# Kernel tuning notes

Measured on AMD Instinct MI355X. Metric: run time of the kernel, lower is better.

The kernel has to match this reference:

```python
"""Hybrid streaming-encoder residual block (1 layer).

Input  x: (BATCH, SEQ, D_MODEL) float32.  Output: (BATCH, SEQ, D_MODEL).
Layer:
  h   = RMSNorm_pre(x)
  P   = h @ w_in   (single combined projection; columns split among
                    attention q/k/v, RWKV-7 r/k/v + low-rank w/a/g, branch gates)
  yA  = chunk-band attention (own chunk + 8 previous chunks, per-head learned
        bias on clipped relative distance)
  yB  = RWKV-7 time mixing (token shift, data-dependent decay, vector-valued
        in-context rate, generalised delta-rule state update, lax.scan over time)
  m   = sigmoid(gA) * (yA @ proj_a) + sigmoid(gB) * (yB @ proj_b)
  x   = x + RMSNorm_post(m @ w_out)
  x   = x + RMSNorm_post2(relu(RMSNorm_pre2(x) @ w_up)^2 @ w_down)
All parameters carry a leading DEPTH axis (one slice per layer).
"""
import jax, jax.numpy as jnp
from jax import lax

D_MODEL = 1024
BATCH = 2
SEQ = 8192
DEPTH = 1

CHUNK = 64
BAND_PREV = 8
BAND = (BAND_PREV + 1) * CHUNK
REL_CLIP = 256
N_REL = REL_CLIP + CHUNK

W_A = D_MODEL // 2
HEAD_A = 64
H_A = W_A // HEAD_A
W_B = D_MODEL // 2
HEAD_B = 64
H_B = W_B // HEAD_B
DECAY_LORA = 64
A_LORA = 64
GATE_LORA = 128
D_FF = 4 * D_MODEL

ATT_COLS = 3 * W_A
RWKV_COLS = 3 * W_B + DECAY_LORA + A_LORA + GATE_LORA
GATE_COLS = 2 * D_MODEL
IN_COLS = ATT_COLS + RWKV_COLS + GATE_COLS

RMS_EPS = 1e-6
GN_EPS = HEAD_B * 1e-5
NEG_INF = -1e30


def rms_norm(x, g):
    xf = x.astype(jnp.float32)
    y = xf * lax.rsqrt(jnp.mean(xf * xf, axis=-1, keepdims=True) + RMS_EPS)
    return (y * g.astype(jnp.float32)).astype(x.dtype)


def chunk_band_attention(q, k, v, rel_bias):
    b, s, h, d = q.shape
    nc = s // CHUNK
    qc = q.reshape(b, nc, CHUNK, h, d)
    pad = ((0, 0), (BAND_PREV * CHUNK, 0), (0, 0), (0, 0))
    kp = jnp.pad(k, pad).reshape(b, nc + BAND_PREV, CHUNK, h, d)
    vp = jnp.pad(v, pad).reshape(b, nc + BAND_PREV, CHUNK, h, d)
    kb = jnp.concatenate([kp[:, o:o + nc] for o in range(BAND_PREV + 1)], axis=2)
    vb = jnp.concatenate([vp[:, o:o + nc] for o in range(BAND_PREV + 1)], axis=2)
    scores = jnp.einsum('bnqhd,bnkhd->bnhqk', qc, kb).astype(jnp.float32) * (d ** -0.5)
    qi = jnp.arange(CHUNK)[:, None]
    kj = jnp.arange(BAND)[None, :]
    dist = qi + BAND_PREV * CHUNK - kj
    idx = jnp.clip(dist, -(CHUNK - 1), REL_CLIP) + (CHUNK - 1)
    bias = rel_bias.astype(jnp.float32)[:, idx]
    valid = (jnp.arange(nc)[:, None] - BAND_PREV + kj // CHUNK) >= 0
    scores = jnp.where(valid[None, :, None, None, :], scores + bias[None, None], NEG_INF)
    p = jax.nn.softmax(scores, axis=-1)
    out = jnp.einsum('bnhqk,bnkhd->bnqhd', p.astype(vb.dtype), vb)
    return out.reshape(b, s, h * d)


def rwkv7_time_mix(p, shift_mu, w0, w2, a0, a2, g2, k_k, k_a, r_k, ln_x_w, ln_x_b):
    b, s, _ = p.shape
    prev = jnp.pad(p, ((0, 0), (1, 0), (0, 0)))[:, :-1]
    p = p + (prev - p) * shift_mu
    splits = [W_B, 2 * W_B, 3 * W_B, 3 * W_B + DECAY_LORA, 3 * W_B + DECAY_LORA + A_LORA]
    r, k, v, cw, ca, cg = jnp.split(p, splits, axis=-1)
    w_log = -jax.nn.softplus(-(w0 + jnp.tanh(cw) @ w2)) - 0.5
    decay = jnp.exp(-jnp.exp(w_log.astype(jnp.float32)))
    a = jax.nn.sigmoid(a0 + ca @ a2)
    g = jax.nn.sigmoid(cg) @ g2

    def heads(t):
        return t.reshape(b, s, H_B, HEAD_B).astype(jnp.float32)

    kk = heads(k * k_k)
    kk = kk / jnp.maximum(jnp.sqrt(jnp.sum(kk * kk, axis=-1, keepdims=True)), 1e-12)
    k = k * (1.0 + (a - 1.0) * k_a)
    r_h, k_h, v_h, a_h, w_h = heads(r), heads(k), heads(v), heads(a), heads(decay)

    def step(state, inp):
        r_t, w_t, k_t, v_t, aa_t, bb_t = inp
        sa = jnp.einsum('bhij,bhj->bhi', state, aa_t)
        state = (state * w_t[:, :, None, :] + sa[..., None] * bb_t[:, :, None, :]
                 + v_t[..., None] * k_t[:, :, None, :])
        y = jnp.einsum('bhij,bhj->bhi', state, r_t)
        return state, y

    xs = tuple(jnp.moveaxis(t, 1, 0) for t in (r_h, w_h, k_h, v_h, -kk, kk * a_h))
    init = jnp.zeros((b, H_B, HEAD_B, HEAD_B), jnp.float32)
    _, ys = lax.scan(step, init, xs)
    y = jnp.moveaxis(ys, 0, 1)
    mu = jnp.mean(y, axis=-1, keepdims=True)
    var = jnp.mean(jnp.square(y - mu), axis=-1, keepdims=True)
    yn = (y - mu) * lax.rsqrt(var + GN_EPS)
    gn_w = ln_x_w.reshape(H_B, HEAD_B).astype(jnp.float32)
    gn_b = ln_x_b.reshape(H_B, HEAD_B).astype(jnp.float32)
    yn = yn * gn_w + gn_b
    bonus = jnp.sum(r_h * k_h * r_k.astype(jnp.float32), axis=-1, keepdims=True) * v_h
    out = (yn + bonus) * heads(g)
    return out.reshape(b, s, W_B).astype(p.dtype)


def setup_inputs(seed: int = 0) -> dict:
    key = jax.random.key(seed)
    ks = jax.random.split(key, 24)
    L = DEPTH

    def nrm(k, shape, scale):
        return jax.random.normal(k, shape, jnp.float32) * scale

    return {
        "x": nrm(ks[0], (BATCH, SEQ, D_MODEL), 1.0),
        "pre_mix_g": 1.0 + nrm(ks[1], (L, D_MODEL), 0.05),
        "w_in": nrm(ks[2], (L, D_MODEL, IN_COLS), D_MODEL ** -0.5),
        "gate_bias": nrm(ks[3], (L, GATE_COLS), 0.1),
        "rel_bias": nrm(ks[4], (L, H_A, N_REL), 0.5),
        "shift_mu": jax.random.uniform(ks[5], (L, RWKV_COLS), jnp.float32),
        "w0": jax.random.uniform(ks[6], (L, W_B), jnp.float32, -5.0, 0.5),
        "w2": nrm(ks[7], (L, DECAY_LORA, W_B), 0.1),
        "a0": nrm(ks[8], (L, W_B), 0.1),
        "a2": nrm(ks[9], (L, A_LORA, W_B), A_LORA ** -0.5),
        "g2": nrm(ks[10], (L, GATE_LORA, W_B), GATE_LORA ** -0.5),
        "k_k": 0.85 + nrm(ks[11], (L, W_B), 0.05),
        "k_a": 1.0 + nrm(ks[12], (L, W_B), 0.05),
        "r_k": nrm(ks[13], (L, H_B, HEAD_B), 0.1),
        "ln_x_w": 1.0 + nrm(ks[14], (L, W_B), 0.05),
        "ln_x_b": nrm(ks[15], (L, W_B), 0.05),
        "proj_a": nrm(ks[16], (L, W_A, D_MODEL), W_A ** -0.5),
        "proj_b": nrm(ks[17], (L, W_B, D_MODEL), W_B ** -0.5),
        "w_out": nrm(ks[18], (L, D_MODEL, D_MODEL), D_MODEL ** -0.5),
        "post_mix_g": 1.0 + nrm(ks[19], (L, D_MODEL), 0.05),
        "pre_ffn_g": 1.0 + nrm(ks[20], (L, D_MODEL), 0.05),
        "w_up": nrm(ks[21], (L, D_MODEL, D_FF), D_MODEL ** -0.5),
        "w_down": nrm(ks[22], (L, D_FF, D_MODEL), D_FF ** -0.5),
        "post_ffn_g": 1.0 + nrm(ks[23], (L, D_MODEL), 0.05),
    }


def reference(x, pre_mix_g, w_in, gate_bias, rel_bias, shift_mu, w0, w2, a0, a2, g2,
              k_k, k_a, r_k, ln_x_w, ln_x_b, proj_a, proj_b, w_out, post_mix_g,
              pre_ffn_g, w_up, w_down, post_ffn_g):
    b, s, _ = x.shape
    for l in range(DEPTH):
        h = rms_norm(x, pre_mix_g[l])
        proj = h @ w_in[l]
        p_att = proj[..., :ATT_COLS]
        p_rwkv = proj[..., ATT_COLS:ATT_COLS + RWKV_COLS]
        p_gate = proj[..., ATT_COLS + RWKV_COLS:] + gate_bias[l]

        q, k, v = jnp.split(p_att, 3, axis=-1)
        shp = (b, s, H_A, HEAD_A)
        y_a = chunk_band_attention(q.reshape(shp), k.reshape(shp), v.reshape(shp), rel_bias[l])
        y_b = rwkv7_time_mix(p_rwkv, shift_mu[l], w0[l], w2[l], a0[l], a2[l], g2[l],
                             k_k[l], k_a[l], r_k[l], ln_x_w[l], ln_x_b[l])

        gate_a = jax.nn.sigmoid(p_gate[..., :D_MODEL])
        gate_b = jax.nn.sigmoid(p_gate[..., D_MODEL:])
        merged = gate_a * (y_a @ proj_a[l]) + gate_b * (y_b @ proj_b[l])
        x = x + rms_norm(merged @ w_out[l], post_mix_g[l])

        hf = rms_norm(x, pre_ffn_g[l])
        u = jnp.square(jax.nn.relu(hf @ w_up[l])) @ w_down[l]
        x = x + rms_norm(u, post_ffn_g[l])
    return x
```

## Files before the change

### kernel.hip

```cpp
#include <hip/hip_runtime.h>
#include <hip/hip_cooperative_groups.h>
#include <cstdio>
#include <cstdint>
namespace cg = cooperative_groups;
namespace pg8 {
#define PG8_LAS __attribute__((address_space(3)))
typedef unsigned short bf16_t;
typedef short bf16x8 __attribute__((ext_vector_type(8)));
typedef float f32x4 __attribute__((ext_vector_type(4)));
typedef unsigned u32x4 __attribute__((ext_vector_type(4)));
constexpr int BM = 256, BK = 64, HALF = 128, HTB = HALF * BK * 2  , STAGE_BYTES = 8 * HTB, NXCD = 8, WGM = 8;

__host__ __device__ __forceinline__ int lds_byte(int r, int c) { const int st = (r >> 4) * 2 + (c >> 5), rr = r & 15, cc = c & 31, ob = rr * 64 + cc * 2; return st * 1024 + (ob ^ (((ob >> 9) & 1) << 5)); }
__host__ __device__ __forceinline__ void stage_rc(int b, int& R, int& C) { const int st = b / 1024, sb = b % 1024, swz = sb ^ (((sb >> 9) & 1) << 5); R = (st >> 1) * 16 + swz / 64; C = (st & 1) * 32 + (swz % 64) / 2; }
__host__ __device__ __forceinline__ int perm32(int rho) { const int n = rho >> 4, i = rho & 15; return 8 * (i >> 2) + 4 * n + (i & 3); }

struct Unit { int pm, pn; };
struct Gemm { const bf16_t* A; const bf16_t* Bt; int M, N, K; };

struct StaticOrder {
    int nM, nN, nwg, G, c;
    __host__ __device__ void init(int M, int N, int G_, int c_) { nM = M / BM; nN = N / BM; nwg = nM * nN; G = G_; c = c_; }
    __host__ __device__ bool next(int i, Unit& u) const {
        const long L = (long)i * G + c; if (L >= nwg) return false;
// ... 128 lines not shown
            const char* a3 = a2 + kstep; const char* b3 = b2 + kstep;
            if (last && has_next) S.a_ready(nxt);
            if constexpr (SP2) {
            PG8_LDB(B0, 0, 0); PG8_LDB(B1, 0, 1); PG8_SCHED; PG8_LDA(At, 0, 0); PG8_STAGE(PG8_SA(1, 1), a1 + hstep, voffA);
            PG8_WAIT_V(8); PG8_WAIT_L(0); PG8_BAR; PG8_MMA(0, 0, At, B0); PG8_MMA(0, 1, At, B1); PG8_BAR; PG8_SCHED;
            PG8_LDA(At, 0, 1); PG8_STAGE(PG8_SB(0, 0), b2, voffB); PG8_STAGE(PG8_SB(0, 1), b2 + hstep, voffB); PG8_STAGE(PG8_SA(0, 0), a2, voffA);
            PG8_WAIT_V(8); PG8_WAIT_L(0); PG8_BAR; PG8_MMA(1, 0, At, B0); PG8_MMA(1, 1, At, B1); PG8_BAR; PG8_SCHED;
            PG8_LDB(B0, 1, 0); PG8_LDB(B1, 1, 1); PG8_SCHED; PG8_LDA(At, 1, 0); PG8_STAGE(PG8_SA(0, 1), a2 + hstep, voffA);
            PG8_WAIT_V(8); PG8_WAIT_L(0); PG8_BAR; PG8_MMA(0, 0, At, B0); PG8_MMA(0, 1, At, B1); PG8_BAR; PG8_SCHED;
            PG8_LDA(At, 1, 1); PG8_STAGE(PG8_SB(1, 0), b3, voffB); PG8_STAGE(PG8_SB(1, 1), b3 + hstep, voffB); PG8_STAGE(PG8_SA(1, 0), a3, voffA);
            PG8_WAIT_V(8); PG8_WAIT_L(0); PG8_BAR; PG8_MMA(1, 0, At, B0); PG8_MMA(1, 1, At, B1); PG8_BAR; PG8_SCHED;
            } else {
            PG8_LDB(B0, 0, 0); PG8_SCHED; PG8_LDA(At, 0, 0); PG8_STAGE(PG8_SA(1, 1), a1 + hstep, voffA);
            PG8_WAIT_L(8); PG8_BAR; PG8_WAIT_L(0); PG8_MMA(0, 0, At, B0); PG8_BAR; PG8_SCHED;
            PG8_LDB(B1, 0, 1); PG8_STAGE(PG8_SB(0, 0), b2, voffB);
            PG8_BAR; PG8_WAIT_L(0); PG8_MMA(0, 1, At, B1); PG8_BAR;
            PG8_LDA(At, 0, 1); PG8_STAGE(PG8_SA(0, 0), a2, voffA);
            PG8_BAR; PG8_WAIT_L(0); PG8_MMA(1, 0, At, B0); PG8_BAR; PG8_SCHED;
            PG8_STAGE(PG8_SB(0, 1), b2 + hstep, voffB);
            PG8_WAIT_V(6); PG8_BAR; PG8_MMA(1, 1, At, B1); PG8_BAR;
            PG8_LDB(B0, 1, 0); PG8_SCHED; PG8_LDA(At, 1, 0); PG8_STAGE(PG8_SA(0, 1), a2 + hstep, voffA);
            PG8_WAIT_L(8); PG8_BAR; PG8_WAIT_L(0); PG8_MMA(0, 0, At, B0); PG8_BAR; PG8_SCHED;
            PG8_LDB(B1, 1, 1); PG8_STAGE(PG8_SB(1, 0), b3, voffB);
            PG8_BAR; PG8_WAIT_L(0); PG8_MMA(0, 1, At, B1); PG8_BAR;
            PG8_LDA(At, 1, 1); PG8_STAGE(PG8_SA(1, 0), a3, voffA);
            PG8_BAR; PG8_WAIT_L(0); PG8_MMA(1, 0, At, B0); PG8_BAR; PG8_SCHED;
            PG8_STAGE(PG8_SB(1, 1), b3 + hstep, voffB);
            PG8_WAIT_V(6); PG8_BAR; PG8_MMA(1, 1, At, B1); PG8_BAR;
            }
        }
        if constexpr (ALIGN_EPI) { if (wr == 0) PG8_BAR; }
        if constexpr (!Epi::AFTER_DRAIN) { E(acc, cur, wr, wc, fr, fq); S.done(cur); }
        if (!has_next) break;
#pragma unroll
        for (int a = 0; a < 2; ++a)
#pragma unroll
            for (int b = 0; b < 2; ++b)
#pragma unroll
                for (int m = 0; m < 4; ++m)
#pragma unroll
                    for (int n = 0; n < 2; ++n) acc[a][b][m][n] = (f32x4){0.f, 0.f, 0.f, 0.f};
        cur = nxt; cA = nA; cB = nB; ++ui;
        if constexpr (ALIGN_EPI) { if (wr == 1) PG8_BAR; }
    }
    PG8_WAIT_V(0);
    if constexpr (!ALIGN_EPI) { if (wr == 0) PG8_BAR; }
    PG8_BAR;
    if constexpr (Epi::AFTER_DRAIN) { E.fused(acc, cur, wr, wc, fr, fq, lds, wid, lane); S.done(cur); }
#undef PG8_SA
#undef PG8_SB
#undef PG8_STAGE
#undef PG8_LDA
#undef PG8_LDB
#undef PG8_MMA
#undef PG8_WAIT_V
#undef PG8_WAIT_L
#undef PG8_BAR
#undef PG8_SCHED
}
}

#ifndef PG8_SP2
#define PG8_SP2 true
#endif
#ifndef PG8_ALIGN
#define PG8_ALIGN true
#endif

#define DI __device__ __forceinline__
#define LAS __attribute__((address_space(3)))
typedef unsigned short bf16;
typedef float f32x4 __attribute__((ext_vector_type(4)));
typedef float f32x16 __attribute__((ext_vector_type(16)));
typedef short bf16x8 __attribute__((ext_vector_type(8)));
typedef unsigned u32x4 __attribute__((ext_vector_type(4)));
typedef unsigned u32x2 __attribute__((ext_vector_type(2)));
using pg8::cvt_pk_bf16; using pg8::bflo; using pg8::bfhi; using pg8::sigmoidf_;

constexpr int SEQ = 8192, NB = 2, M = NB * SEQ, D = 1024, FF = 4096;
constexpr int NWAVES = 8, NTHR = 512;
constexpr int LDS_BYTES = 136 * 1024;
constexpr int MISC_OFF = 128 * 1024;
constexpr float RMS_EPS = 1e-6f, GN_EPS = 64e-5f;
#ifndef SEQ_SCAN
#define SEQ_SCAN 0
#endif

constexpr size_t KiB = 1024, MiB = 1u << 20;
constexpr size_t W_A = 1 * MiB;
constexpr size_t W_V = W_A + 2816 * 1024 * 2;
constexpr size_t W_G = W_V + 512 * 1024 * 2;
constexpr size_t W_PA = W_G + 2048 * 1024 * 2;
constexpr size_t W_PB = W_PA + 1 * MiB;
constexpr size_t W_O = W_PB + 1 * MiB;
constexpr size_t W_UP = W_O + 2 * MiB;
constexpr size_t W_DN = W_UP + 8 * MiB;
constexpr size_t W_L2 = W_DN + 8 * MiB;
constexpr size_t W_LA = W_L2 + 64 * KiB;
constexpr size_t W_LG = W_LA + 64 * KiB;
constexpr size_t WS_XN = 32 * MiB;
constexpr size_t WS_Q = 64 * MiB, WS_K = 80 * MiB, WS_VT = 96 * MiB;
constexpr size_t WS_AA = 112 * MiB, WS_BB = 128 * MiB, WS_K2 = 144 * MiB, WS_WR = 160 * MiB;
constexpr size_t WS_WW = 176 * MiB;
constexpr size_t WS_VV = 208 * MiB, WS_GG = 224 * MiB;
constexpr size_t WS_SC = 240 * MiB;
constexpr size_t WS_SCH = WS_K;
constexpr size_t WS_YB = WS_VT;
constexpr size_t WS_G = 112 * MiB;
constexpr size_t WS_TMP = 176 * MiB;
constexpr size_t WS_MG = 208 * MiB;
constexpr size_t WS_Z = 32 * MiB;
constexpr size_t WS_HF = 96 * MiB;
constexpr size_t WS_H = 128 * MiB;
static_assert(W_LG + 128 * KiB <= WS_XN, "weights fit below XN");
constexpr size_t O_MT = 0, O_SL = 16 * MiB, O_YI = 32 * MiB, O_YL = 48 * MiB;

struct Params { const float* in[24]; float* out; unsigned char* ws; };
enum { I_X = 0, I_PREG, I_WIN, I_GBIAS, I_RELB, I_MU, I_W0, I_W2, I_A0, I_A2, I_G2, I_KK, I_KA, I_RK, I_LNW, I_LNB, I_PA, I_PB, I_WO, I_POSTG, I_PREF, I_WUP, I_WDN, I_POSTF };

DI float wave_sum(float v) {
#pragma unroll
    for (int o = 1; o < 64; o <<= 1) v += __shfl_xor(v, o);
    return v;
}
DI float quad_sum(float x) {
    x += __builtin_bit_cast(float, __builtin_amdgcn_update_dpp(0, __builtin_bit_cast(int, x), 0xB1, 0xF, 0xF, true));
    x += __builtin_bit_cast(float, __builtin_amdgcn_update_dpp(0, __builtin_bit_cast(int, x), 0x4E, 0xF, 0xF, true));
    return x;
}
DI float row16_sum(float x) {
    x += __shfl_xor(x, 1); x += __shfl_xor(x, 2); x += __shfl_xor(x, 4); x += __shfl_xor(x, 8);
    return x;
}

DI void p0_transpose_item(const float* W, int K, int ldw, int src_c0, int ncols, bf16* WT, int dst_r0, LAS float* scr, int item, int lane) {
    const int nblk = ncols / 32, kb = item / nblk, nb = item % nblk, k0 = 64 * kb, n0 = 32 * nb;
#pragma unroll 8
    for (int i = 0; i < 32; ++i) { const int kk = 2 * i + (lane >> 5); scr[kk * 33 + (lane & 31)] = W[(size_t)(k0 + kk) * ldw + src_c0 + n0 + (lane & 31)]; }
    asm volatile("s_waitcnt lgkmcnt(0)" ::: "memory");
    const int c = lane & 7;
#pragma unroll
    for (int j = 0; j < 4; ++j) { const int n = (lane >> 3) + 8 * j; const LAS float* s = scr + (8 * c) * 33 + n;
        u32x4 o; o.x = cvt_pk_bf16(s[0 * 33], s[1 * 33]); o.y = cvt_pk_bf16(s[2 * 33], s[3 * 33]); o.z = cvt_pk_bf16(s[4 * 33], s[5 * 33]); o.w = cvt_pk_bf16(s[6 * 33], s[7 * 33]);
        *(u32x4*)(WT + (size_t)(dst_r0 + n0 + n) * K + k0 + 8 * c) = o; }
    asm volatile("s_waitcnt lgkmcnt(0)" ::: "memory");
}
DI void rms_row_to_bf16(const float* xrow, const float* g, bf16* orow, int lane) {
    const f32x4* xr = (const f32x4*)xrow + lane; const f32x4* gr = (const f32x4*)g + lane;
    f32x4 v[4]; float s = 0.f;
#pragma unroll
    for (int j = 0; j < 4; ++j) { v[j] = xr[64 * j]; s += (v[j].x * v[j].x + v[j].y * v[j].y) + (v[j].z * v[j].z + v[j].w * v[j].w); }
    const float rs = rsqrtf(wave_sum(s) * (1.f / D) + RMS_EPS);
    u32x2* o8 = (u32x2*)orow + lane;
#pragma unroll
    for (int j = 0; j < 4; ++j) { const f32x4 gg = gr[64 * j]; u32x2 w; w.x = cvt_pk_bf16(v[j].x * rs * gg.x, v[j].y * rs * gg.y); w.y = cvt_pk_bf16(v[j].z * rs * gg.z, v[j].w * rs * gg.w); o8[64 * j] = w; }
}
DI void phase0(const Params& p, LAS unsigned char* lds, int wave, int lane) {
    LAS float* scr = (LAS float*)(lds + wave * 16384);
    unsigned char* ws = p.ws;
    const int gw = blockIdx.x * NWAVES + wave, NGW = gridDim.x * NWAVES;
    constexpr int IT_QK = 16 * 32, IT_V = 16 * 16, IT_R = 16 * 56, IT_G = 16 * 64, IT_PA = 8 * 32, IT_PB = 8 * 32, IT_O = 16 * 32, IT_UP = 16 * 128, IT_DN = 64 * 32, IT_L2 = 16, IT_LA = 16, IT_LG = 2 * 16;
    constexpr int NITEMS = IT_QK + IT_V + IT_R + IT_G + IT_PA + IT_PB + IT_O + IT_UP + IT_DN + IT_L2 + IT_LA + IT_LG;
    for (int it = gw; it < NITEMS; it += NGW) {
        int r = it;
        if (r < IT_QK) { p0_transpose_item(p.in[I_WIN], 1024, 5376, 0, 1024, (bf16*)(ws + W_A), 0, scr, r, lane); continue; } r -= IT_QK;
        if (r < IT_V) { p0_transpose_item(p.in[I_WIN], 1024, 5376, 1024, 512, (bf16*)(ws + W_V), 0, scr, r, lane); continue; } r -= IT_V;
        if (r < IT_R) { p0_transpose_item(p.in[I_WIN], 1024, 5376, 1536, 1792, (bf16*)(ws + W_A), 1024, scr, r, lane); continue; } r -= IT_R;
        if (r < IT_G) { p0_transpose_item(p.in[I_WIN], 1024, 5376, 3328, 2048, (bf16*)(ws + W_G), 0, scr, r, lane); continue; } r -= IT_G;
        if (r < IT_PA) { p0_transpose_item(p.in[I_PA], 512, 1024, 0, 1024, (bf16*)(ws + W_PA), 0, scr, r, lane); continue; } r -= IT_PA;
        if (r < IT_PB) { p0_transpose_item(p.in[I_PB], 512, 1024, 0, 1024, (bf16*)(ws + W_PB), 0, scr, r, lane); continue; } r -= IT_PB;
        if (r < IT_O) { p0_transpose_item(p.in[I_WO], 1024, 1024, 0, 1024, (bf16*)(ws + W_O), 0, scr, r, lane); continue; } r -= IT_O;
        if (r < IT_UP) { p0_transpose_item(p.in[I_WUP], 1024, 4096, 0, 4096, (bf16*)(ws + W_UP), 0, scr, r, lane); continue; } r -= IT_UP;
        if (r < IT_DN) { p0_transpose_item(p.in[I_WDN], 4096, 1024, 0, 1024, (bf16*)(ws + W_DN), 0, scr, r, lane); continue; } r -= IT_DN;
        if (r < IT_L2) { p0_transpose_item(p.in[I_W2], 64, 512, 0, 512, (bf16*)(ws + W_L2), 0, scr, r, lane); continue; } r -= IT_L2;
        if (r < IT_LA) { p0_transpose_item(p.in[I_A2], 64, 512, 0, 512, (bf16*)(ws + W_LA), 0, scr, r, lane); continue; } r -= IT_LA;
        p0_transpose_item(p.in[I_G2], 128, 512, 0, 512, (bf16*)(ws + W_LG), 0, scr, r, lane);
    }
    bf16* XN = (bf16*)(ws + WS_XN);
    for (int m = gw; m < M; m += NGW) rms_row_to_bf16(p.in[I_X] + (size_t)m * D, p.in[I_PREG], XN + (size_t)m * D, lane);
}

DI float tanhf_(float x) { const float e = __expf(-2.f * fabsf(x)); const float t = (1.f - e) / (1.f + e); return x < 0.f ? -t : t; }
DI void phase2(const Params& p, LAS unsigned char* lds, int wave, int lane) {
    unsigned char* ws = p.ws;
    const bf16* Rraw = (const bf16*)p.out;
    const float* mu = p.in[I_MU];
    constexpr int APITCH = 264;
    LAS bf16* At = (LAS bf16*)lds;
    const bf16* w2t = (const bf16*)(ws + W_L2); const bf16* a2t = (const bf16*)(ws + W_LA); const bf16* g2t = (const bf16*)(ws + W_LG);
    bf16* AA = (bf16*)(ws + WS_AA); bf16* BB = (bf16*)(ws + WS_BB); bf16* K2 = (bf16*)(ws + WS_K2); bf16* WR = (bf16*)(ws + WS_WR);
    float* WW = (float*)(ws + WS_WW); bf16* VV = (bf16*)(ws + WS_VV); bf16* GG = (bf16*)(ws + WS_GG); float* SC = (float*)(ws + WS_SC);
    const int tid = wave * 64 + lane, h = wave, c = lane & 15, q = lane >> 4;
    for (int tt = blockIdx.x; tt < M / 16; tt += gridDim.x) {
        const int m0 = tt * 16;
        __syncthreads();
#pragma unroll
        for (int i = 0; i < 8; ++i) {
            const int e = tid + NTHR * i, tk = e >> 8, ci = e & 255, m = m0 + tk, col = 1536 + ci;
            const float cur = bflo((unsigned)Rraw[(size_t)m * 1792 + col]);
            const float prv = (m & (SEQ - 1)) ? bflo((unsigned)Rraw[(size_t)(m - 1) * 1792 + col]) : 0.f;
            float x = cur + (prv - cur) * mu[col];
            if (ci < 64) x = tanhf_(x); else if (ci >= 128) x = sigmoidf_(x);
            At[tk * APITCH + ci] = (bf16)(cvt_pk_bf16(x, 0.f) & 0xffffu);
        }
        __syncthreads();
        f32x4 accw[4], acca[4], accg[4];
#pragma unroll
        for (int nt = 0; nt < 4; ++nt) { accw[nt] = (f32x4){0.f, 0.f, 0.f, 0.f}; acca[nt] = accw[nt]; accg[nt] = accw[nt]; }
        const LAS bf16* arow = At + (lane & 15) * APITCH + 8 * q;
#pragma unroll
        for (int ks = 0; ks < 2; ++ks) {
            const bf16x8 aw = *(const LAS bf16x8*)(arow + 32 * ks), aa_ = *(const LAS bf16x8*)(arow + 64 + 32 * ks);
#pragma unroll
            for (int nt = 0; nt < 4; ++nt) {
                const size_t wrow = (size_t)(h * 64 + 16 * nt + c);
                const bf16x8 bw = *(const bf16x8*)(w2t + wrow * 64 + 32 * ks + 8 * q), ba = *(const bf16x8*)(a2t + wrow * 64 + 32 * ks + 8 * q);
                accw[nt] = __builtin_amdgcn_mfma_f32_16x16x32_bf16(aw, bw, accw[nt], 0, 0, 0);
// ... 121 lines not shown
DI void scan_local(int chunk, const unsigned char* ws, unsigned char* ob, int lane) {
    const bf16* AA = (const bf16*)(ws + WS_AA); const bf16* BB = (const bf16*)(ws + WS_BB); const bf16* K2 = (const bf16*)(ws + WS_K2); const bf16* WR = (const bf16*)(ws + WS_WR);
    const float* WW = (const float*)(ws + WS_WW); const bf16* VV = (const bf16*)(ws + WS_VV); const float* SC = (const float*)(ws + WS_SC);
    const int bh = chunk >> 7, b = bh >> 3, h = bh & 7, cc = chunk & 127;
    const int l4 = lane & 3, rg = lane >> 2;
    const size_t m0 = (size_t)b * SEQ + 64 * cc;
    const int colb = h * 64 + 16 * l4;
    float s[4][16];
#pragma unroll
    for (int rr = 0; rr < 4; ++rr)
#pragma unroll
        for (int jj = 0; jj < 16; ++jj) s[rr][jj] = (TYPE == 0 && (16 * l4 + jj == 4 * rg + rr)) ? 1.f : 0.f;
    bf16* Yo = (bf16*)(ob + (TYPE == 0 ? O_YI : O_YL)) + (size_t)chunk * 4096;
    u32x4 raa0, raa1, rbb0, rbb1, rk20 = {0, 0, 0, 0}, rk21 = {0, 0, 0, 0}, rwr0, rwr1; f32x4 rw0, rw1, rw2, rw3, rsc; u32x2 rv = {0, 0};
    const unsigned off0 = (unsigned)((m0 * 512 + colb) * 2), voff0 = (unsigned)((m0 * 512 + h * 64 + 4 * rg) * 2), soff0 = (unsigned)((m0 * 8 + h) * 16);
#define SCAN_LOAD1(tt) do { const unsigned o_ = off0 + (unsigned)(tt) * 1024u; \
        raa0 = *(const u32x4*)((const char*)AA + o_); raa1 = *(const u32x4*)((const char*)AA + o_ + 16); rwr0 = *(const u32x4*)((const char*)WR + o_); rwr1 = *(const u32x4*)((const char*)WR + o_ + 16); \
        rsc = *(const f32x4*)((const char*)SC + soff0 + (unsigned)(tt) * 128u); \
        if (TYPE == 1) { rv = *(const u32x2*)((const char*)VV + voff0 + (unsigned)(tt) * 1024u); } } while (0)
#define SCAN_LOAD2(tt) do { const unsigned o_ = off0 + (unsigned)(tt) * 1024u; \
        rbb0 = *(const u32x4*)((const char*)BB + o_); rbb1 = *(const u32x4*)((const char*)BB + o_ + 16); \
        if (TYPE == 1) { rk20 = *(const u32x4*)((const char*)K2 + o_); rk21 = *(const u32x4*)((const char*)K2 + o_ + 16); } } while (0)
#define SCAN_LOAD3(tt) do { const unsigned o_ = 2u * (off0 + (unsigned)(tt) * 1024u); \
        rw0 = *(const f32x4*)((const char*)WW + o_); rw1 = *(const f32x4*)((const char*)WW + o_ + 16); rw2 = *(const f32x4*)((const char*)WW + o_ + 32); rw3 = *(const f32x4*)((const char*)WW + o_ + 48); } while (0)
    SCAN_LOAD1(0); SCAN_LOAD2(0); SCAN_LOAD3(0);
    for (int t = 0; t < 64; ++t) {
        const int mn = t < 63 ? t + 1 : 63;
        float aa[16], wr[16];
#pragma unroll
        for (int e = 0; e < 4; ++e) { aa[2 * e] = bflo(raa0[e]); aa[2 * e + 1] = bfhi(raa0[e]); aa[8 + 2 * e] = bflo(raa1[e]); aa[8 + 2 * e + 1] = bfhi(raa1[e]);
                                      wr[2 * e] = bflo(rwr0[e]); wr[2 * e + 1] = bfhi(rwr0[e]); wr[8 + 2 * e] = bflo(rwr1[e]); wr[8 + 2 * e + 1] = bfhi(rwr1[e]); }
        const float br = rsc.x, kr = rsc.y;
        float vr[4] = {0.f, 0.f, 0.f, 0.f};
        if (TYPE == 1) { vr[0] = bflo(rv.x); vr[1] = bfhi(rv.x); vr[2] = bflo(rv.y); vr[3] = bfhi(rv.y); }
        __builtin_amdgcn_sched_barrier(0);
        SCAN_LOAD1(mn);
        __builtin_amdgcn_sched_barrier(0);
        float sa[4], yv[4];
#pragma unroll
        for (int rr = 0; rr < 4; ++rr) {
            float p1 = 0.f, p1b = 0.f, p2 = 0.f, p2b = 0.f;
#pragma unroll
            for (int jj = 0; jj < 16; jj += 2) { p1 = fmaf(s[rr][jj], aa[jj], p1); p1b = fmaf(s[rr][jj + 1], aa[jj + 1], p1b); p2 = fmaf(s[rr][jj], wr[jj], p2); p2b = fmaf(s[rr][jj + 1], wr[jj + 1], p2b); }
            sa[rr] = quad_sum(p1 + p1b);
            const float yp = quad_sum(p2 + p2b);
            yv[rr] = yp + sa[rr] * br + (TYPE == 1 ? vr[rr] * kr : 0.f);
        }
        if (l4 == 0) { u32x2 w; w.x = cvt_pk_bf16(yv[0], yv[1]); w.y = cvt_pk_bf16(yv[2], yv[3]); *(u32x2*)(Yo + t * 64 + 4 * rg) = w; }
        float bb[16], k2[16];
#pragma unroll
        for (int e = 0; e < 4; ++e) { bb[2 * e] = bflo(rbb0[e]); bb[2 * e + 1] = bfhi(rbb0[e]); bb[8 + 2 * e] = bflo(rbb1[e]); bb[8 + 2 * e + 1] = bfhi(rbb1[e]);
                                      k2[2 * e] = bflo(rk20[e]); k2[2 * e + 1] = bfhi(rk20[e]); k2[8 + 2 * e] = bflo(rk21[e]); k2[8 + 2 * e + 1] = bfhi(rk21[e]); }
        __builtin_amdgcn_sched_barrier(0);
        SCAN_LOAD2(mn);
        __builtin_amdgcn_sched_barrier(0);
        {
            float wv[16];
#pragma unroll
            for (int e = 0; e < 4; ++e) { wv[e] = rw0[e]; wv[4 + e] = rw1[e]; wv[8 + e] = rw2[e]; wv[12 + e] = rw3[e]; }
            if (TYPE == 1) {
#pragma unroll
                for (int rr = 0; rr < 4; ++rr)
#pragma unroll
                    for (int jj = 0; jj < 16; ++jj) s[rr][jj] = fmaf(s[rr][jj], wv[jj], fmaf(sa[rr], bb[jj], vr[rr] * k2[jj]));
            } else {
#pragma unroll
                for (int rr = 0; rr < 4; ++rr)
#pragma unroll
                    for (int jj = 0; jj < 16; ++jj) s[rr][jj] = fmaf(s[rr][jj], wv[jj], sa[rr] * bb[jj]);
            }
        }
        __builtin_amdgcn_sched_barrier(0);
        SCAN_LOAD3(mn);
        __builtin_amdgcn_sched_barrier(0);
    }
#undef SCAN_LOAD1
#undef SCAN_LOAD2
#undef SCAN_LOAD3
    if (TYPE == 0) {
        bf16* Mt = (bf16*)(ob + O_MT) + (size_t)chunk * 4096;
#pragma unroll
        for (int jj = 0; jj < 16; ++jj) { u32x2 w; w.x = cvt_pk_bf16(s[0][jj], s[1][jj]); w.y = cvt_pk_bf16(s[2][jj], s[3][jj]); *(u32x2*)(Mt + (16 * l4 + jj) * 64 + 4 * rg) = w; }
    } else {
        bf16* Sl = (bf16*)(ob + O_SL) + (size_t)chunk * 4096;
#pragma unroll
        for (int rr = 0; rr < 4; ++rr) {
            u32x4 w0, w1;
#pragma unroll
            for (int e = 0; e < 4; ++e) { w0[e] = cvt_pk_bf16(s[rr][2 * e], s[rr][2 * e + 1]); w1[e] = cvt_pk_bf16(s[rr][8 + 2 * e], s[rr][8 + 2 * e + 1]); }
            *(u32x4*)(Sl + (4 * rg + rr) * 64 + 16 * l4) = w0; *(u32x4*)(Sl + (4 * rg + rr) * 64 + 16 * l4 + 8) = w1;
        }
    }
}

#define MFMA16(a, b, c) __builtin_amdgcn_mfma_f32_16x16x32_bf16((a), (b), (c), 0, 0, 0)
DI void scan_prop(int task, unsigned char* ws, const unsigned char* ob, LAS bf16* sl, int lane) {
    const int bh = task >> 2, ib = task & 3, c = lane & 15, q = lane >> 4;
    const bf16* MtB = (const bf16*)(ob + O_MT); const bf16* SlB = (const bf16*)(ob + O_SL); bf16* Sch = (bf16*)(ws + WS_SCH);
    f32x4 acc[4];
#pragma unroll
    for (int nt = 0; nt < 4; ++nt) acc[nt] = (f32x4){0.f, 0.f, 0.f, 0.f};
    for (int cc = 0; cc < 128; ++cc) {
        const size_t cb = (size_t)(bh * 128 + cc) * 4096;
#pragma unroll
        for (int nt = 0; nt < 4; ++nt)
#pragma unroll
            for (int rp = 0; rp < 4; ++rp) {
                const bf16 v = (bf16)(cvt_pk_bf16(acc[nt][rp], 0.f) & 0xffffu);
                sl[(4 * q + rp) * 72 + 16 * nt + c] = v;
                Sch[cb + (size_t)(16 * ib + 4 * q + rp) * 64 + 16 * nt + c] = v;
            }
#pragma unroll
        for (int nt = 0; nt < 4; ++nt)
#pragma unroll
            for (int rp = 0; rp < 4; ++rp) acc[nt][rp] = bflo((unsigned)SlB[cb + (size_t)(16 * ib + 4 * q + rp) * 64 + 16 * nt + c]);
#pragma unroll
        for (int ks = 0; ks < 2; ++ks) {
            const bf16x8 a = *(const LAS bf16x8*)(sl + (lane & 15) * 72 + 32 * ks + 8 * q);
#pragma unroll
            for (int nt = 0; nt < 4; ++nt) { const bf16x8 bm = *(const bf16x8*)(MtB + cb + (size_t)(16 * nt + c) * 64 + 32 * ks + 8 * q); acc[nt] = MFMA16(a, bm, acc[nt]); }
        }
    }
}

DI void scan_out(int task, const Params& p, int lane) {
    unsigned char* ws = p.ws; const unsigned char* ob = (const unsigned char*)p.out;
    const int chunk = task >> 2, mt = task & 3, bh = chunk >> 7, b = bh >> 3, h = bh & 7, cc = chunk & 127, c = lane & 15, q = lane >> 4;
    const size_t cb = (size_t)chunk * 4096;
    const bf16* YI = (const bf16*)(ob + O_YI) + cb; const bf16* YL = (const bf16*)(ob + O_YL) + cb; const bf16* Sch = (const bf16*)(ws + WS_SCH) + cb;
    const bf16* VV = (const bf16*)(ws + WS_VV); const bf16* GG = (const bf16*)(ws + WS_GG); const float* SC = (const float*)(ws + WS_SC); bf16* yB = (bf16*)(ws + WS_YB);
    f32x4 acc[4];
#pragma unroll
    for (int nt = 0; nt < 4; ++nt)
#pragma unroll
        for (int rp = 0; rp < 4; ++rp) acc[nt][rp] = bflo((unsigned)YL[(16 * mt + 4 * q + rp) * 64 + 16 * nt + c]);
#pragma unroll
    for (int ks = 0; ks < 2; ++ks) {
        const bf16x8 a = *(const bf16x8*)(YI + (16 * mt + (lane & 15)) * 64 + 32 * ks + 8 * q);
#pragma unroll
        for (int nt = 0; nt < 4; ++nt) { const bf16x8 bs = *(const bf16x8*)(Sch + (16 * nt + c) * 64 + 32 * ks + 8 * q); acc[nt] = MFMA16(a, bs, acc[nt]); }
    }
#pragma unroll
    for (int rp = 0; rp < 4; ++rp) {
        const size_t m = (size_t)b * SEQ + 64 * cc + 16 * mt + 4 * q + rp;
        float sm = (acc[0][rp] + acc[1][rp]) + (acc[2][rp] + acc[3][rp]);
        const float mean = row16_sum(sm) * (1.f / 64.f);
        float sv = 0.f;
#pragma unroll
        for (int nt = 0; nt < 4; ++nt) { const float d = acc[nt][rp] - mean; sv += d * d; }
        const float rstd = rsqrtf(row16_sum(sv) * (1.f / 64.f) + GN_EPS);
        const float bonus = SC[(m * 8 + h) * 4 + 2];
#pragma unroll
        for (int nt = 0; nt < 4; ++nt) {
            const int col = h * 64 + 16 * nt + c;
            const float yn = (acc[nt][rp] - mean) * rstd * p.in[I_LNW][col] + p.in[I_LNB][col];
            const float o = (yn + bonus * bflo((unsigned)VV[m * 512 + col])) * bflo((unsigned)GG[m * 512 + col]);
            yB[m * 512 + col] = (bf16)(cvt_pk_bf16(o, 0.f) & 0xffffu);
        }
    }
}

DI void row_pass1(const float* x, const float* z, const float* g1, const float* g2, float* out, bf16* hf, int lane) {
    f32x4 v[4]; float s = 0.f;
#pragma unroll
    for (int j = 0; j < 4; ++j) { v[j] = ((const f32x4*)z)[lane + 64 * j]; s += (v[j].x * v[j].x + v[j].y * v[j].y) + (v[j].z * v[j].z + v[j].w * v[j].w); }
    const float rs = rsqrtf(wave_sum(s) * (1.f / D) + RMS_EPS);
    float s2 = 0.f;
#pragma unroll
    for (int j = 0; j < 4; ++j) { const f32x4 xx = ((const f32x4*)x)[lane + 64 * j], gg = ((const f32x4*)g1)[lane + 64 * j]; v[j] = xx + v[j] * rs * gg; ((f32x4*)out)[lane + 64 * j] = v[j];
        s2 += (v[j].x * v[j].x + v[j].y * v[j].y) + (v[j].z * v[j].z + v[j].w * v[j].w); }
    const float rs2 = rsqrtf(wave_sum(s2) * (1.f / D) + RMS_EPS);
#pragma unroll
    for (int j = 0; j < 4; ++j) { const f32x4 gg = ((const f32x4*)g2)[lane + 64 * j]; u32x2 w; w.x = cvt_pk_bf16(v[j].x * rs2 * gg.x, v[j].y * rs2 * gg.y); w.y = cvt_pk_bf16(v[j].z * rs2 * gg.z, v[j].w * rs2 * gg.w); ((u32x2*)hf)[lane + 64 * j] = w; }
}
DI void row_pass2(const float* u, const float* g, float* out, int lane) {
    f32x4 v[4]; float s = 0.f;
#pragma unroll
    for (int j = 0; j < 4; ++j) { v[j] = ((const f32x4*)u)[lane + 64 * j]; s += (v[j].x * v[j].x + v[j].y * v[j].y) + (v[j].z * v[j].z + v[j].w * v[j].w); }
    const float rs = rsqrtf(wave_sum(s) * (1.f / D) + RMS_EPS);
#pragma unroll
    for (int j = 0; j < 4; ++j) { const f32x4 xx = ((const f32x4*)out)[lane + 64 * j], gg = ((const f32x4*)g)[lane + 64 * j]; ((f32x4*)out)[lane + 64 * j] = xx + v[j] * rs * gg; }
}

template <int MODE> DI void run_gemm(LAS unsigned char* lds, const bf16* A, const bf16* Bt, int m, int n, int k, const pg8::Epi<MODE>& E) {
    __syncthreads();
    pg8::Gemm g{A, Bt, m, n, k}; pg8::StaticOrder S; S.init(m, n, (int)gridDim.x, (int)blockIdx.x);
    pg8::gemm_phase<pg8::Epi<MODE>, pg8::StaticOrder, PG8_ALIGN, PG8_SP2>(lds, g, S, E);
    __syncthreads();
}

__global__ void __launch_bounds__(NTHR) fwd(Params p) {
    extern __shared__ __attribute__((aligned(16))) unsigned char lds_raw[];
    LAS unsigned char* lds = (LAS unsigned char*)lds_raw;
    cg::grid_group grid = cg::this_grid();
#define PHASE_IDS() int tid = threadIdx.x; asm volatile("" : "+v"(tid) :: "memory"); const int lane = tid & 63, wave = __builtin_amdgcn_readfirstlane(tid >> 6); \
    const int gw = blockIdx.x * NWAVES + wave, NGW = gridDim.x * NWAVES; (void)gw; (void)NGW; (void)lane
    unsigned char* ws = p.ws; unsigned char* ob = (unsigned char*)p.out;

    { PHASE_IDS(); phase0(p, lds, wave, lane); }
    grid.sync();

    { pg8::Epi<0> E{}; E.o0 = (bf16*)(ws + WS_Q); E.o1 = (bf16*)(ws + WS_K); E.o2 = (bf16*)ob; E.ldc = 512;
      run_gemm<0>(lds, (const bf16*)(ws + WS_XN), (const bf16*)(ws + W_A), M, 2816, 1024, E); }
    { pg8::Epi<1> E{}; E.o0 = (bf16*)(ws + WS_VT); E.ldc = M;
      run_gemm<1>(lds, (const bf16*)(ws + W_V), (const bf16*)(ws + WS_XN), 512, M, 1024, E); }
    grid.sync();

    { PHASE_IDS(); phase2(p, lds, wave, lane); }
    grid.sync();

    {
        PHASE_IDS();
        LAS float* biasL = (LAS float*)lds;
        for (int i = tid; i < 8 * 320; i += NTHR) biasL[i] = p.in[I_RELB][i];
        __syncthreads();
        for (int t = gw; t < 4096; t += NGW) attn_task(t, (const bf16*)(ws + WS_Q), (const bf16*)(ws + WS_K), (const bf16*)(ws + WS_VT), (bf16*)(ws + WS_Q), biasL, lane);
        for (int t = gw; t < 4096; t += NGW) { if (t & 1) scan_local<1>(t >> 1, ws, ob, lane); else scan_local<0>(t >> 1, ws, ob, lane); }
    }
    grid.sync();

    { PHASE_IDS(); if (gw < 64) scan_prop(gw, ws, ob, (LAS bf16*)(lds + wave * 2304), lane); }
    grid.sync();

    { PHASE_IDS(); for (int t = gw; t < 8192; t += NGW) scan_out(t, p, lane); }
    { pg8::Epi<2> E{}; E.o0 = (bf16*)(ws + WS_G); E.ldc = 2048; E.bias = p.in[I_GBIAS];
      run_gemm<2>(lds, (const bf16*)(ws + WS_XN), (const bf16*)(ws + W_G), M, 2048, 1024, E); }
    grid.sync();

    { pg8::Epi<3> E{}; E.o0 = (bf16*)(ws + WS_TMP); E.ldc = 1024; E.gate = (const bf16*)(ws + WS_G); E.gcol0 = 0;
      run_gemm<3>(lds, (const bf16*)(ws + WS_Q), (const bf16*)(ws + W_PA), M, 1024, 512, E); }
    { pg8::Epi<4> E{}; E.o0 = (bf16*)(ws + WS_MG); E.ldc = 1024; E.gate = (const bf16*)(ws + WS_G); E.gcol0 = 1024; E.tmp = (const bf16*)(ws + WS_TMP);
      run_gemm<4>(lds, (const bf16*)(ws + WS_YB), (const bf16*)(ws + W_PB), M, 1024, 512, E); }
    grid.sync();

    { pg8::Epi<5> E{}; E.of = (float*)(ws + WS_Z); E.ldc = 1024;
      run_gemm<5>(lds, (const bf16*)(ws + WS_MG), (const bf16*)(ws + W_O), M, 1024, 1024, E); }
    grid.sync();
    { PHASE_IDS(); for (int m = gw; m < M; m += NGW)
        row_pass1(p.in[I_X] + (size_t)m * D, (const float*)(ws + WS_Z) + (size_t)m * D, p.in[I_POSTG], p.in[I_PREF], p.out + (size_t)m * D, (bf16*)(ws + WS_HF) + (size_t)m * D, lane); }
    grid.sync();

    { pg8::Epi<6> E{}; E.o0 = (bf16*)(ws + WS_H); E.ldc = FF;
      run_gemm<6>(lds, (const bf16*)(ws + WS_HF), (const bf16*)(ws + W_UP), M, FF, 1024, E); }
    grid.sync();

    { pg8::Epi<5> E{}; E.of = (float*)(ws + WS_Z); E.ldc = 1024;
      run_gemm<5>(lds, (const bf16*)(ws + WS_H), (const bf16*)(ws + W_DN), M, 1024, FF, E); }
    grid.sync();
    PHASE_IDS(); for (int m = gw; m < M; m += NGW) row_pass2((const float*)(ws + WS_Z) + (size_t)m * D, p.in[I_POSTF], p.out + (size_t)m * D, lane);
}

extern "C" void kernel_launch(void* const* d_in, const int* in_sizes, int n_in, void* d_out, int out_size,
                              void* d_ws, size_t ws_size, hipStream_t stream) {
    static int grid_blocks = 0;
    if (!grid_blocks) {
        int dev = 0, cus = 0, per_cu = 0;
        (void)hipGetDevice(&dev);
        (void)hipDeviceGetAttribute(&cus, hipDeviceAttributeMultiprocessorCount, dev);
        (void)hipFuncSetAttribute((const void*)fwd, hipFuncAttributeMaxDynamicSharedMemorySize, LDS_BYTES);
        (void)hipOccupancyMaxActiveBlocksPerMultiprocessor(&per_cu, (const void*)fwd, NTHR, LDS_BYTES);
        if (per_cu < 1) per_cu = 1;
        grid_blocks = cus * per_cu;
        if (n_in != 24 || out_size != M * D || ws_size < 256 * MiB) fprintf(stderr, "kernel_launch: unexpected shapes n_in %d out %d ws %zu\n", n_in, out_size, ws_size);
    }
    Params p{};
    for (int i = 0; i < 24; ++i) p.in[i] = (const float*)d_in[i];
    p.out = (float*)d_out; p.ws = (unsigned char*)d_ws;
    void* args[] = {&p};
    hipError_t e = hipLaunchCooperativeKernel((void*)fwd, dim3(grid_blocks), dim3(NTHR), args, LDS_BYTES, stream);
    if (e != hipSuccess) fprintf(stderr, "cooperative launch failed: %s (grid %d)\n", hipGetErrorString(e), grid_blocks);
}
```

Baseline: 1.767 ms.

## Replace grid.sync with hierarchical XCD barrier, overlap attention with scan, pipeline scan_prop

Replaces cooperative grid.sync with a custom two-level barrier: blocks first count arrivals per XCD, then a single leader per XCD meets at a top-level counter. The barrier words are zeroed by a memset before each launch. Attention and local scan tasks now run concurrently on separate halves of each block's waves instead of one after the other. scan_prop gets a changed Sl layout for vectorised loads and prefetches the next chunk, and PROBE macros add optional duplicated phases for timing. The hand-written barrier adds risk from relaxed atomics and a timeout escape path, and the memset adds a small cost to every launch.

```diff
diff --git a/kernel.hip b/kernel.hip
--- a/kernel.hip
+++ b/kernel.hip
@@ -234,6 +234,9 @@
 constexpr int LDS_BYTES = 136 * 1024;
 constexpr int MISC_OFF = 128 * 1024;
 constexpr float RMS_EPS = 1e-6f, GN_EPS = 64e-5f;
+#ifndef PROBE
+#define PROBE 0
+#endif
 #ifndef SEQ_SCAN
 #define SEQ_SCAN 0
 #endif
@@ -285,6 +288,75 @@
     return x;
 }
 
+typedef __attribute__((address_space(1))) unsigned gu32;
+#define XB_TMO      128
+#define XB_XCNT(j)  (256  + 64 * (j))
+#define XB_XSUB(j)  (1280 + 64 * (j))
+#define XB_XGEN(j)  (2304 + 64 * (j))
+#define XB_TOP      3328
+#define XB_TOPGEN   3392
+#define XCD_BAR_WORDS 3456
+#define XB_SPIN_CAP (1u << 18)
+
+__device__ __forceinline__ unsigned xb_ld(unsigned* p)              { return __hip_atomic_load(p, __ATOMIC_RELAXED, __HIP_MEMORY_SCOPE_AGENT); }
+__device__ __forceinline__ unsigned xb_add(unsigned* p, unsigned v) { return __hip_atomic_fetch_add(p, v, __ATOMIC_RELAXED, __HIP_MEMORY_SCOPE_AGENT); }
+__device__ __forceinline__ unsigned xb_xcc_id() { return (unsigned)__builtin_amdgcn_s_getreg((3 << 11) | 20) & 0xFu; }
+#define XB_SPIN(cond, bar) do { unsigned _sp = 0; while (cond) { __builtin_amdgcn_s_sleep(1); \
+    if ((++_sp & 255u) == 0u) { if (xb_ld(&(bar)[XB_TMO])) break; if (_sp > XB_SPIN_CAP) { atomicAdd(&(bar)[XB_TMO], 1u); break; } } } } while (0)
+
+struct XcdBarrier {
+    unsigned* bar; unsigned x;
+    volatile LAS unsigned* st;
+};
+
+__device__ __forceinline__ XcdBarrier xcd_barrier_post(unsigned* bar, volatile LAS unsigned* st) {
+    XcdBarrier b; b.bar = bar; b.x = xb_xcc_id(); b.st = st;
+    if (threadIdx.x == 0) (void)xb_add(&bar[XB_XCNT(b.x)], 1u);
+    return b;
+}
+__device__ __forceinline__ void xcd_barrier_complete(unsigned* bar, unsigned x, unsigned& nloc, unsigned& nx) {
+    const unsigned G = gridDim.x * gridDim.y * gridDim.z;
+    unsigned sum, cnt, mine, sp = 0u;
+    for (;;) {
+        sum = 0u; cnt = 0u; mine = 0u;
+#pragma unroll
+        for (unsigned j = 0; j < 16; ++j) { const unsigned c = xb_ld(&bar[XB_XCNT(j)]); sum += c; cnt += (c > 0u) ? 1u : 0u; mine = (j == x) ? c : mine; }
+        if (sum == G) break;
+        __builtin_amdgcn_s_sleep(1);
+        if ((++sp & 255u) == 0u) { if (xb_ld(&bar[XB_TMO])) break; if (sp > XB_SPIN_CAP) { atomicAdd(&bar[XB_TMO], 1u); break; } }
+    }
+    nloc = mine > 0u ? mine : 1u; nx = cnt > 0u ? cnt : 1u;
+}
+
+__device__ __forceinline__ void xcd_barrier(const XcdBarrier& b) {
+    asm volatile("s_waitcnt vmcnt(0)" ::: "memory");
+    __syncthreads();
+    if (threadIdx.x == 0) {
+        unsigned* bar = b.bar;
+        __builtin_amdgcn_s_waitcnt(0);
+        unsigned nloc = b.st[0], nx = b.st[1];
+        if (nloc == 0u) { xcd_barrier_complete(bar, b.x, nloc, nx); b.st[0] = nloc; b.st[1] = nx; }
+        const unsigned old = xb_add(&bar[XB_XSUB(b.x)], 1u);
+        const unsigned gen = old / nloc;
+        if (old + 1u == (gen + 1u) * nloc) {
+            __builtin_amdgcn_fence(__ATOMIC_RELEASE, "agent");
+            asm volatile("s_waitcnt vmcnt(0)" ::: "memory");
+            const unsigned og = xb_add(&bar[XB_TOP], 1u);
+            const unsigned tg = og / nx;
+            if (og + 1u == (tg + 1u) * nx) xb_add(&bar[XB_TOPGEN], 1u);
+            else XB_SPIN(xb_ld(&bar[XB_TOPGEN]) == tg, bar);
+            __builtin_amdgcn_fence(__ATOMIC_ACQUIRE, "agent");
+            xb_add(&bar[XB_XGEN(b.x)], 1u);
+            asm volatile("s_waitcnt vmcnt(0)" ::: "memory");
+        } else {
+            XB_SPIN(xb_ld(&bar[XB_XGEN(b.x)]) == gen, bar);
+            __builtin_amdgcn_fence(__ATOMIC_ACQUIRE, "agent");
+            asm volatile("s_waitcnt vmcnt(0)" ::: "memory");
+        }
+    }
+    __syncthreads();
+}
+
 DI void p0_transpose_item(const float* W, int K, int ldw, int src_c0, int ncols, bf16* WT, int dst_r0, LAS float* scr, int item, int lane) {
     const int nblk = ncols / 32, kb = item / nblk, nb = item % nblk, k0 = 64 * kb, n0 = 32 * nb;
 #pragma unroll 8
@@ -572,45 +644,46 @@
 #pragma unroll
         for (int jj = 0; jj < 16; ++jj) { u32x2 w; w.x = cvt_pk_bf16(s[0][jj], s[1][jj]); w.y = cvt_pk_bf16(s[2][jj], s[3][jj]); *(u32x2*)(Mt + (16 * l4 + jj) * 64 + 4 * rg) = w; }
     } else {
-        bf16* Sl = (bf16*)(ob + O_SL) + (size_t)chunk * 4096;
-#pragma unroll
-        for (int rr = 0; rr < 4; ++rr) {
-            u32x4 w0, w1;
-#pragma unroll
-            for (int e = 0; e < 4; ++e) { w0[e] = cvt_pk_bf16(s[rr][2 * e], s[rr][2 * e + 1]); w1[e] = cvt_pk_bf16(s[rr][8 + 2 * e], s[rr][8 + 2 * e + 1]); }
-            *(u32x4*)(Sl + (4 * rg + rr) * 64 + 16 * l4) = w0; *(u32x4*)(Sl + (4 * rg + rr) * 64 + 16 * l4 + 8) = w1;
-        }
+        bf16* Sl = (bf16*)(ob + O_SL) + (size_t)chunk * 4096 + (size_t)(rg >> 2) * 1024 + (size_t)(16 * (rg & 3)) * 16 + 4 * l4;
+#pragma unroll
+        for (int jj = 0; jj < 16; ++jj) { u32x2 w; w.x = cvt_pk_bf16(s[0][jj], s[1][jj]); w.y = cvt_pk_bf16(s[2][jj], s[3][jj]); *(u32x2*)(Sl + jj * 16) = w; }
     }
 }
 
 #define MFMA16(a, b, c) __builtin_amdgcn_mfma_f32_16x16x32_bf16((a), (b), (c), 0, 0, 0)
 DI void scan_prop(int task, unsigned char* ws, const unsigned char* ob, LAS bf16* sl, int lane) {
     const int bh = task >> 2, ib = task & 3, c = lane & 15, q = lane >> 4;
-    const bf16* MtB = (const bf16*)(ob + O_MT); const bf16* SlB = (const bf16*)(ob + O_SL); bf16* Sch = (bf16*)(ws + WS_SCH);
+    const bf16* MtB = (const bf16*)(ob + O_MT) + (size_t)bh * 128 * 4096 + (size_t)c * 64 + 8 * q;
+    const bf16* SlB = (const bf16*)(ob + O_SL) + (size_t)bh * 128 * 4096 + (size_t)ib * 1024 + (size_t)lane * 16;
+    bf16* Sch = (bf16*)(ws + WS_SCH) + (size_t)bh * 128 * 4096 + (size_t)(16 * ib + (lane & 15)) * 64 + 8 * q;
     f32x4 acc[4];
 #pragma unroll
     for (int nt = 0; nt < 4; ++nt) acc[nt] = (f32x4){0.f, 0.f, 0.f, 0.f};
+    bf16x8 bm[2][4]; u32x4 sl0, sl1;
+#define PROP_LOAD(cc_) do { const size_t cb_ = (size_t)(cc_) * 4096; \
+        _Pragma("unroll") for (int ks = 0; ks < 2; ++ks) _Pragma("unroll") for (int nt = 0; nt < 4; ++nt) bm[ks][nt] = *(const bf16x8*)(MtB + cb_ + nt * 1024 + 32 * ks); \
+        sl0 = *(const u32x4*)(SlB + cb_); sl1 = *(const u32x4*)(SlB + cb_ + 8); } while (0)
+    PROP_LOAD(0);
     for (int cc = 0; cc < 128; ++cc) {
-        const size_t cb = (size_t)(bh * 128 + cc) * 4096;
 #pragma unroll
         for (int nt = 0; nt < 4; ++nt)
 #pragma unroll
-            for (int rp = 0; rp < 4; ++rp) {
-                const bf16 v = (bf16)(cvt_pk_bf16(acc[nt][rp], 0.f) & 0xffffu);
-                sl[(4 * q + rp) * 72 + 16 * nt + c] = v;
-                Sch[cb + (size_t)(16 * ib + 4 * q + rp) * 64 + 16 * nt + c] = v;
-            }
-#pragma unroll
-        for (int nt = 0; nt < 4; ++nt)
-#pragma unroll
-            for (int rp = 0; rp < 4; ++rp) acc[nt][rp] = bflo((unsigned)SlB[cb + (size_t)(16 * ib + 4 * q + rp) * 64 + 16 * nt + c]);
-#pragma unroll
-        for (int ks = 0; ks < 2; ++ks) {
-            const bf16x8 a = *(const LAS bf16x8*)(sl + (lane & 15) * 72 + 32 * ks + 8 * q);
-#pragma unroll
-            for (int nt = 0; nt < 4; ++nt) { const bf16x8 bm = *(const bf16x8*)(MtB + cb + (size_t)(16 * nt + c) * 64 + 32 * ks + 8 * q); acc[nt] = MFMA16(a, bm, acc[nt]); }
-        }
-    }
+            for (int rp = 0; rp < 4; ++rp) sl[(4 * q + rp) * 72 + 16 * nt + c] = (bf16)(cvt_pk_bf16(acc[nt][rp], 0.f) & 0xffffu);
+        bf16x8 cm[2][4];
+#pragma unroll
+        for (int ks = 0; ks < 2; ++ks)
+#pragma unroll
+            for (int nt = 0; nt < 4; ++nt) cm[ks][nt] = bm[ks][nt];
+#pragma unroll
+        for (int e = 0; e < 4; ++e) { acc[0][e] = (e & 1) ? bfhi(sl0[e >> 1]) : bflo(sl0[e >> 1]); acc[1][e] = (e & 1) ? bfhi(sl0[2 + (e >> 1)]) : bflo(sl0[2 + (e >> 1)]);
+                                      acc[2][e] = (e & 1) ? bfhi(sl1[e >> 1]) : bflo(sl1[e >> 1]); acc[3][e] = (e & 1) ? bfhi(sl1[2 + (e >> 1)]) : bflo(sl1[2 + (e >> 1)]); }
+        { const int cn = cc < 127 ? cc + 1 : 127; PROP_LOAD(cn); }
+        const bf16x8 a0 = *(const LAS bf16x8*)(sl + (lane & 15) * 72 + 8 * q), a1 = *(const LAS bf16x8*)(sl + (lane & 15) * 72 + 32 + 8 * q);
+        *(bf16x8*)(Sch + (size_t)cc * 4096) = a0; *(bf16x8*)(Sch + (size_t)cc * 4096 + 32) = a1;
+#pragma unroll
+        for (int nt = 0; nt < 4; ++nt) { acc[nt] = MFMA16(a0, cm[0][nt], acc[nt]); acc[nt] = MFMA16(a1, cm[1][nt], acc[nt]); }
+    }
+#undef PROP_LOAD
 }
 
 DI void scan_out(int task, const Params& p, int lane) {
@@ -686,57 +759,98 @@
 #define PHASE_IDS() int tid = threadIdx.x; asm volatile("" : "+v"(tid) :: "memory"); const int lane = tid & 63, wave = __builtin_amdgcn_readfirstlane(tid >> 6); \
     const int gw = blockIdx.x * NWAVES + wave, NGW = gridDim.x * NWAVES; (void)gw; (void)NGW; (void)lane
     unsigned char* ws = p.ws; unsigned char* ob = (unsigned char*)p.out;
+    volatile LAS unsigned* MISC = (volatile LAS unsigned*)(lds + MISC_OFF);
+    if (threadIdx.x < 64) MISC[threadIdx.x] = 0u;
+    __syncthreads();
+    const XcdBarrier bar = xcd_barrier_post((unsigned*)ws, MISC + 8);
+#define GRID_BAR() xcd_barrier(bar)
 
     { PHASE_IDS(); phase0(p, lds, wave, lane); }
-    grid.sync();
+#if PROBE == 7
+    { PHASE_IDS(); phase0(p, lds, wave, lane); }
+#endif
+#if PROBE == 8
+    for (int i_ = 0; i_ < 10; ++i_) grid.sync();
+#endif
+    GRID_BAR();
 
     { pg8::Epi<0> E{}; E.o0 = (bf16*)(ws + WS_Q); E.o1 = (bf16*)(ws + WS_K); E.o2 = (bf16*)ob; E.ldc = 512;
       run_gemm<0>(lds, (const bf16*)(ws + WS_XN), (const bf16*)(ws + W_A), M, 2816, 1024, E); }
     { pg8::Epi<1> E{}; E.o0 = (bf16*)(ws + WS_VT); E.ldc = M;
       run_gemm<1>(lds, (const bf16*)(ws + W_V), (const bf16*)(ws + WS_XN), 512, M, 1024, E); }
-    grid.sync();
+#if PROBE == 5
+    { pg8::Epi<0> E{}; E.o0 = (bf16*)(ws + WS_Q); E.o1 = (bf16*)(ws + WS_K); E.o2 = (bf16*)ob; E.ldc = 512;
+      run_gemm<0>(lds, (const bf16*)(ws + WS_XN), (const bf16*)(ws + W_A), M, 2816, 1024, E); }
+#endif
+#if PROBE == 6
+    { pg8::Epi<1> E{}; E.o0 = (bf16*)(ws + WS_VT); E.ldc = M;
+      run_gemm<1>(lds, (const bf16*)(ws + W_V), (const bf16*)(ws + WS_XN), 512, M, 1024, E); }
+#endif
+    GRID_BAR();
 
     { PHASE_IDS(); phase2(p, lds, wave, lane); }
-    grid.sync();
+#if PROBE == 1
+    { PHASE_IDS(); phase2(p, lds, wave, lane); }
+#endif
+    GRID_BAR();
 
     {
         PHASE_IDS();
         LAS float* biasL = (LAS float*)lds;
         for (int i = tid; i < 8 * 320; i += NTHR) biasL[i] = p.in[I_RELB][i];
         __syncthreads();
-        for (int t = gw; t < 4096; t += NGW) attn_task(t, (const bf16*)(ws + WS_Q), (const bf16*)(ws + WS_K), (const bf16*)(ws + WS_VT), (bf16*)(ws + WS_Q), biasL, lane);
+        const int hw = blockIdx.x * 4 + (wave & 3), NHW = NGW >> 1;
+        if (wave & 4) { for (int t = hw; t < 4096; t += NHW) { if (t & 1) scan_local<1>(t >> 1, ws, ob, lane); else scan_local<0>(t >> 1, ws, ob, lane); } }
+        else { for (int t = hw; t < 4096; t += NHW) attn_task(t, (const bf16*)(ws + WS_Q), (const bf16*)(ws + WS_K), (const bf16*)(ws + WS_VT), (bf16*)(ws + WS_Q), biasL, lane); }
+#if PROBE == 3
         for (int t = gw; t < 4096; t += NGW) { if (t & 1) scan_local<1>(t >> 1, ws, ob, lane); else scan_local<0>(t >> 1, ws, ob, lane); }
-    }
-    grid.sync();
+#endif
+    }
+    GRID_BAR();
+#if PROBE == 2
+    {
+        PHASE_IDS();
+        LAS float* biasL = (LAS float*)lds;
+        for (int t = gw; t < 4096; t += NGW) attn_task(t, (const bf16*)(ws + WS_Q), (const bf16*)(ws + WS_K), (const bf16*)(ws + WS_VT), (bf16*)(ws + WS_K), biasL, lane);
+    }
+    GRID_BAR();
+#endif
 
     { PHASE_IDS(); if (gw < 64) scan_prop(gw, ws, ob, (LAS bf16*)(lds + wave * 2304), lane); }
-    grid.sync();
+    GRID_BAR();
 
     { PHASE_IDS(); for (int t = gw; t < 8192; t += NGW) scan_out(t, p, lane); }
+#if PROBE == 4
+    { PHASE_IDS(); for (int t = gw; t < 8192; t += NGW) scan_out(t, p, lane); }
+#endif
     { pg8::Epi<2> E{}; E.o0 = (bf16*)(ws + WS_G); E.ldc = 2048; E.bias = p.in[I_GBIAS];
       run_gemm<2>(lds, (const bf16*)(ws + WS_XN), (const bf16*)(ws + W_G), M, 2048, 1024, E); }
-    grid.sync();
+    GRID_BAR();
 
     { pg8::Epi<3> E{}; E.o0 = (bf16*)(ws + WS_TMP); E.ldc = 1024; E.gate = (const bf16*)(ws + WS_G); E.gcol0 = 0;
       run_gemm<3>(lds, (const bf16*)(ws + WS_Q), (const bf16*)(ws + W_PA), M, 1024, 512, E); }
     { pg8::Epi<4> E{}; E.o0 = (bf16*)(ws + WS_MG); E.ldc = 1024; E.gate = (const bf16*)(ws + WS_G); E.gcol0 = 1024; E.tmp = (const bf16*)(ws + WS_TMP);
       run_gemm<4>(lds, (const bf16*)(ws + WS_YB), (const bf16*)(ws + W_PB), M, 1024, 512, E); }
-    grid.sync();
+    GRID_BAR();
 
     { pg8::Epi<5> E{}; E.of = (float*)(ws + WS_Z); E.ldc = 1024;
       run_gemm<5>(lds, (const bf16*)(ws + WS_MG), (const bf16*)(ws + W_O), M, 1024, 1024, E); }
-    grid.sync();
+    GRID_BAR();
     { PHASE_IDS(); for (int m = gw; m < M; m += NGW)
         row_pass1(p.in[I_X] + (size_t)m * D, (const float*)(ws + WS_Z) + (size_t)m * D, p.in[I_POSTG], p.in[I_PREF], p.out + (size_t)m * D, (bf16*)(ws + WS_HF) + (size_t)m * D, lane); }
-    grid.sync();
+    GRID_BAR();
 
     { pg8::Epi<6> E{}; E.o0 = (bf16*)(ws + WS_H); E.ldc = FF;
       run_gemm<6>(lds, (const bf16*)(ws + WS_HF), (const bf16*)(ws + W_UP), M, FF, 1024, E); }
-    grid.sync();
+#if PROBE == 9
+    { pg8::Epi<6> E{}; E.o0 = (bf16*)(ws + WS_H); E.ldc = FF;
+      run_gemm<6>(lds, (const bf16*)(ws + WS_HF), (const bf16*)(ws + W_UP), M, FF, 1024, E); }
+#endif
+    GRID_BAR();
 
     { pg8::Epi<5> E{}; E.of = (float*)(ws + WS_Z); E.ldc = 1024;
       run_gemm<5>(lds, (const bf16*)(ws + WS_H), (const bf16*)(ws + W_DN), M, 1024, FF, E); }
-    grid.sync();
+    GRID_BAR();
     PHASE_IDS(); for (int m = gw; m < M; m += NGW) row_pass2((const float*)(ws + WS_Z) + (size_t)m * D, p.in[I_POSTF], p.out + (size_t)m * D, lane);
 }
 
@@ -753,6 +867,7 @@
         grid_blocks = cus * per_cu;
         if (n_in != 24 || out_size != M * D || ws_size < 256 * MiB) fprintf(stderr, "kernel_launch: unexpected shapes n_in %d out %d ws %zu\n", n_in, out_size, ws_size);
     }
+    (void)hipMemsetAsync(d_ws, 0, 16384, stream);
     Params p{};
     for (int i = 0; i < 24; ++i) p.in[i] = (const float*)d_in[i];
     p.out = (float*)d_out; p.ws = (unsigned char*)d_ws;
```

Result: faster. 1.415 ms (-20.0%).
